# Optimization experiments

Hardware: AMD Instinct MI355X
Metric: run time of the kernel (lower is better)

## Reference

```python
import jax, jax.numpy as jnp
from jax import lax
import numpy as np

D_MODEL = 1024
BATCH = 32
SEQ = 2048
DEPTH = 2

CHUNK = 64
N_BRANCH = 4
D_MIX = 512
LRU_BLOCKS = 8
LRU_BLOCK = D_MIX // LRU_BLOCKS
LRU_CONV = 4
LRU_C = 8.0
SCONV_WIDTH = 3
RWKV_HEAD = 64
RWKV_HEADS = D_MIX // RWKV_HEAD
DECAY_LORA = 64
ICLR_LORA = 64
GATE_LORA = 128
GN_EPS = RWKV_HEAD * 1e-5
ATT_HEAD = 64
ATT_HEADS = D_MIX // ATT_HEAD
LEFT_CHUNKS = 8
BAND = (LEFT_CHUNKS + 1) * CHUNK
REL_CLIP = 128
NEG_INF = -1e30
D_FF = 4 * D_MODEL
D_PLE = 256
ALPHA = (2 * DEPTH) ** 0.25
BETA = (8 * DEPTH) ** -0.25
LN_EPS = 1e-5
COLS_A = 2 * D_MIX
COLS_B = 3 * D_MIX
COLS_C = 3 * D_MIX + DECAY_LORA + ICLR_LORA + GATE_LORA
COLS_D = 3 * D_MIX
IN_COLS = COLS_A + COLS_B + COLS_C + COLS_D
IN_SPLITS = (COLS_A, COLS_A + COLS_B, COLS_A + COLS_B + COLS_C)
RWKV_SPLITS = (D_MIX, 2 * D_MIX, 3 * D_MIX, 3 * D_MIX + DECAY_LORA, 3 * D_MIX + DECAY_LORA + ICLR_LORA)


def layer_norm(x, g, b):
    xf = x.astype(jnp.float32)
    mu = xf.mean(-1, keepdims=True)
    var = jnp.square(xf - mu).mean(-1, keepdims=True)
    return ((xf - mu) * lax.rsqrt(var + LN_EPS) * g + b).astype(x.dtype)


def causal_dwconv(x, w):
    k_width, chans = w.shape
    return lax.conv_general_dilated(x, w[:, None, :], window_strides=(1,), padding=[(k_width - 1, 0)],
                                    dimension_numbers=('NWC', 'WIO', 'NWC'), feature_group_count=chans)


def token_shift(z):
    return jnp.pad(z, ((0, 0), (1, 0), (0, 0)))[:, :-1]


def _linear_combine(left, right):
    a_l, b_l = left
    a_r, b_r = right
    return a_l * a_r, a_r * b_l + b_r


def rglru_branch(xa, ya, conv_w, conv_b, wr, br, wi, bi, lam):
    bsz, seq, _ = xa.shape
    xc = causal_dwconv(xa, conv_w) + conv_b
    xg = xc.reshape(bsz, seq, LRU_BLOCKS, LRU_BLOCK)
    r = jax.nn.sigmoid(jnp.einsum('bsgi,gij->bsgj', xg, wr).reshape(bsz, seq, D_MIX) + br)
    i = jax.nn.sigmoid(jnp.einsum('bsgi,gij->bsgj', xg, wi).reshape(bsz, seq, D_MIX) + bi)
    log_a = -LRU_C * r.astype(jnp.float32) * jax.nn.softplus(-lam.astype(jnp.float32))
    a = jnp.exp(log_a)
    u = (i * xc).astype(jnp.float32) * jnp.sqrt(-jnp.expm1(2.0 * log_a))
    _, h = lax.associative_scan(_linear_combine, (a, u), axis=1)
    return h.astype(xa.dtype) * jax.nn.gelu(ya, approximate=True)


def short_conv_branch(b_gate, c_gate, xh, conv_w):
    return b_gate * causal_dwconv(c_gate * xh, conv_w)


def rwkv7_branch(z, mu, w0, w2, a0, a2, g2, k_k, k_a, r_k, gn_g, gn_b):
    bsz, seq, _ = z.shape
    f32 = jnp.float32
    z = z + (token_shift(z) - z) * mu
    r, k, v, wd, ad, gd = jnp.split(z, RWKV_SPLITS, axis=-1)
    w_log = -jax.nn.softplus(-(w0 + jnp.tanh(wd) @ w2).astype(f32)) - 0.5
    decay = jnp.exp(-jnp.exp(w_log))
    a = jax.nn.sigmoid(a0 + ad @ a2)
    g = jax.nn.sigmoid(gd) @ g2

    def heads(t):
        return t.astype(f32).reshape(bsz, seq, RWKV_HEADS, RWKV_HEAD)

    kk = heads(k * k_k)
    kk = kk / jnp.maximum(jnp.sqrt(jnp.sum(kk * kk, axis=-1, keepdims=True)), 1e-12)
    k = heads(k * (1.0 + (a - 1.0) * k_a))
    r, v, a, decay = heads(r), heads(v), heads(a), heads(decay)

    def time_major(t):
        return jnp.moveaxis(t, 1, 0)

    def step(state, inp):
        r_t, w_t, k_t, v_t, a_t, b_t = inp
        sa = jnp.einsum('bhvk,bhk->bhv', state, a_t)
        state = (state * w_t[:, :, None, :] + sa[..., None] * b_t[:, :, None, :]
                 + v_t[..., None] * k_t[:, :, None, :])
        return state, jnp.einsum('bhvk,bhk->bhv', state, r_t)

    state0 = jnp.zeros((bsz, RWKV_HEADS, RWKV_HEAD, RWKV_HEAD), f32)
    _, o = lax.scan(step, state0, (time_major(r), time_major(decay), time_major(k), time_major(v),
                                   time_major(-kk), time_major(kk * a)))
    o = jnp.moveaxis(o, 0, 1)
    mean = o.mean(-1, keepdims=True)
    var = jnp.square(o - mean).mean(-1, keepdims=True)
    o = ((o - mean) * lax.rsqrt(var + GN_EPS) * gn_g.reshape(RWKV_HEADS, RWKV_HEAD)
         + gn_b.reshape(RWKV_HEADS, RWKV_HEAD))
    o = o + jnp.sum(r * k * r_k, axis=-1, keepdims=True) * v
    return (o.reshape(bsz, seq, D_MIX) * g).astype(z.dtype)


def chunk_attention(q, k, v, rel_bias):
    bsz, seq, _ = q.shape
    n_chunks = seq // CHUNK

    def heads(t):
        return t.reshape(bsz, seq, ATT_HEADS, ATT_HEAD).transpose(0, 2, 1, 3)

    q = heads(q) * (ATT_HEAD ** -0.5)
    pad = ((0, 0), (0, 0), (BAND - CHUNK, 0), (0, 0))
    k = jnp.pad(heads(k), pad)
    v = jnp.pad(heads(v), pad)
    rel = (BAND - CHUNK) + np.arange(CHUNK)[:, None] - np.arange(BAND)[None, :]
    bias = rel_bias[:, np.clip(rel, -REL_CLIP, REL_CLIP) + REL_CLIP].astype(jnp.float32)
    band_offsets = jnp.arange(BAND)

    def one_chunk(c):
        start = c * CHUNK
        qc = lax.dynamic_slice_in_dim(q, start, CHUNK, axis=2)
        kc = lax.dynamic_slice_in_dim(k, start, BAND, axis=2)
        vc = lax.dynamic_slice_in_dim(v, start, BAND, axis=2)
        s = jnp.einsum('bhqd,bhkd->bhqk', qc, kc).astype(jnp.float32) + bias
        valid = (start - (BAND - CHUNK) + band_offsets) >= 0
        s = jnp.where(valid, s, NEG_INF)
        pr = jax.nn.softmax(s, axis=-1).astype(vc.dtype)
        return jnp.einsum('bhqk,bhkd->bhqd', pr, vc)

    o = lax.map(one_chunk, jnp.arange(n_chunks))
    return o.transpose(1, 0, 3, 2, 4).reshape(bsz, seq, D_MIX)


def setup_inputs(seed: int = 0) -> dict:
    key = jax.random.key(seed)
    keys = iter(jax.random.split(key, 48))
    f32 = jnp.float32
    L = DEPTH

    def nrm(shape, scale):
        return jax.random.normal(next(keys), shape, f32) * scale

    x = nrm((BATCH, SEQ, D_MODEL), 1.0)
    p = nrm((DEPTH, BATCH, SEQ, D_PLE), 1.0)
    w_in = nrm((L, D_MODEL, IN_COLS), D_MODEL ** -0.5)
    lru_conv_w = nrm((L, LRU_CONV, D_MIX), LRU_CONV ** -0.5)
    lru_conv_b = nrm((L, D_MIX), 0.01)
    lru_wr = nrm((L, LRU_BLOCKS, LRU_BLOCK, LRU_BLOCK), LRU_BLOCK ** -0.5)
    lru_br = nrm((L, D_MIX), 0.01)
    lru_wi = nrm((L, LRU_BLOCKS, LRU_BLOCK, LRU_BLOCK), LRU_BLOCK ** -0.5)
    lru_bi = nrm((L, D_MIX), 0.01)
    a_pow = jax.random.uniform(next(keys), (L, D_MIX), f32, 0.9, 0.999)
    s_lam = a_pow ** (1.0 / LRU_C)
    lru_lambda = jnp.log(s_lam) - jnp.log1p(-s_lam)
    sconv_w = nrm((L, SCONV_WIDTH, D_MIX), SCONV_WIDTH ** -0.5)
    rwkv_mu = jax.random.uniform(next(keys), (L, COLS_C), f32)
    rwkv_w0 = jax.random.uniform(next(keys), (L, D_MIX), f32, -6.0, -1.0)
    rwkv_w2 = nrm((L, DECAY_LORA, D_MIX), 0.1)
    rwkv_a0 = nrm((L, D_MIX), 0.1)
    rwkv_a2 = nrm((L, ICLR_LORA, D_MIX), ICLR_LORA ** -0.5)
    rwkv_g2 = nrm((L, GATE_LORA, D_MIX), GATE_LORA ** -0.5)
    rwkv_k_k = 0.85 + nrm((L, D_MIX), 0.02)
    rwkv_k_a = 1.0 + nrm((L, D_MIX), 0.02)
    rwkv_r_k = nrm((L, RWKV_HEADS, RWKV_HEAD), 0.1)
    rwkv_gn_g = 1.0 + nrm((L, D_MIX), 0.02)
    rwkv_gn_b = nrm((L, D_MIX), 0.01)
    rel_bias = nrm((ATT_HEADS, 2 * REL_CLIP + 1), 0.5)
    w_branch = nrm((L, N_BRANCH, D_MIX, D_MODEL), D_MIX ** -0.5 * BETA)
    w_gate = nrm((L, N_BRANCH, D_MODEL, D_MODEL), D_MODEL ** -0.5)
    b_gate = nrm((L, N_BRANCH, D_MODEL), 0.01)
    w_out = nrm((L, D_MODEL, D_MODEL), D_MODEL ** -0.5 * BETA)
    ln1_g = 1.0 + nrm((L, D_MODEL), 0.02)
    ln1_b = nrm((L, D_MODEL), 0.01)
    w_ff1 = nrm((L, D_MODEL, D_FF), D_MODEL ** -0.5)
    w_ff2 = nrm((L, D_FF, D_MODEL), D_FF ** -0.5 * BETA)
    w_ple = nrm((L, D_PLE, D_MODEL), D_PLE ** -0.5)
    w_ple_gate = nrm((L, D_MODEL, D_MODEL), D_MODEL ** -0.5)
    b_ple_gate = nrm((L, D_MODEL), 0.01)
    ln2_g = 1.0 + nrm((L, D_MODEL), 0.02)
    ln2_b = nrm((L, D_MODEL), 0.01)
    return {'x': x, 'p': p, 'w_in': w_in,
            'lru_conv_w': lru_conv_w, 'lru_conv_b': lru_conv_b, 'lru_wr': lru_wr, 'lru_br': lru_br,
            'lru_wi': lru_wi, 'lru_bi': lru_bi, 'lru_lambda': lru_lambda,
            'sconv_w': sconv_w,
            'rwkv_mu': rwkv_mu, 'rwkv_w0': rwkv_w0, 'rwkv_w2': rwkv_w2, 'rwkv_a0': rwkv_a0,
            'rwkv_a2': rwkv_a2, 'rwkv_g2': rwkv_g2, 'rwkv_k_k': rwkv_k_k, 'rwkv_k_a': rwkv_k_a,
            'rwkv_r_k': rwkv_r_k, 'rwkv_gn_g': rwkv_gn_g, 'rwkv_gn_b': rwkv_gn_b,
            'rel_bias': rel_bias, 'w_branch': w_branch, 'w_gate': w_gate, 'b_gate': b_gate,
            'w_out': w_out, 'ln1_g': ln1_g, 'ln1_b': ln1_b, 'w_ff1': w_ff1, 'w_ff2': w_ff2,
            'w_ple': w_ple, 'w_ple_gate': w_ple_gate, 'b_ple_gate': b_ple_gate,
            'ln2_g': ln2_g, 'ln2_b': ln2_b}


def reference(x, p, w_in, lru_conv_w, lru_conv_b, lru_wr, lru_br, lru_wi, lru_bi, lru_lambda,
              sconv_w, rwkv_mu, rwkv_w0, rwkv_w2, rwkv_a0, rwkv_a2, rwkv_g2, rwkv_k_k, rwkv_k_a,
              rwkv_r_k, rwkv_gn_g, rwkv_gn_b, rel_bias, w_branch, w_gate, b_gate, w_out, ln1_g, ln1_b,
              w_ff1, w_ff2, w_ple, w_ple_gate, b_ple_gate, ln2_g, ln2_b):
    for l in range(DEPTH):
        h = x @ w_in[l]
        h_a, h_b, h_c, h_d = jnp.split(h, IN_SPLITS, axis=-1)
        xa, ya = jnp.split(h_a, 2, axis=-1)
        y_a = rglru_branch(xa, ya, lru_conv_w[l], lru_conv_b[l], lru_wr[l], lru_br[l],
                           lru_wi[l], lru_bi[l], lru_lambda[l])
        b_g, c_g, xh = jnp.split(h_b, 3, axis=-1)
        y_b = short_conv_branch(b_g, c_g, xh, sconv_w[l])
        y_c = rwkv7_branch(h_c, rwkv_mu[l], rwkv_w0[l], rwkv_w2[l], rwkv_a0[l], rwkv_a2[l], rwkv_g2[l],
                           rwkv_k_k[l], rwkv_k_a[l], rwkv_r_k[l], rwkv_gn_g[l], rwkv_gn_b[l])
        q, k, v = jnp.split(h_d, 3, axis=-1)
        y_d = chunk_attention(q, k, v, rel_bias)
        branches = (y_a, y_b, y_c, y_d)
        merged = jax.nn.sigmoid(x @ w_gate[l, 0] + b_gate[l, 0]) * (branches[0] @ w_branch[l, 0])
        for n in range(1, N_BRANCH):
            merged = merged + jax.nn.sigmoid(x @ w_gate[l, n] + b_gate[l, n]) * (branches[n] @ w_branch[l, n])
        x = layer_norm(ALPHA * x + merged @ w_out[l], ln1_g[l], ln1_b[l])
        ff = jnp.square(jax.nn.relu(x @ w_ff1[l])) @ w_ff2[l]
        ple = (p[l] @ w_ple[l]) * jax.nn.sigmoid(x @ w_ple_gate[l] + b_ple_gate[l])
        x = layer_norm(ALPHA * x + ff + ple, ln2_g[l], ln2_b[l])
    return x
```

## Files before the change

### kernel.hip

```cpp
#include <hip/hip_runtime.h>
#include <hip/hip_cooperative_groups.h>
#include <cstdio>
#include <cstdint>
namespace cg = cooperative_groups;

#ifndef REPK
#define REPK -1
#endif
#ifndef REPN
#define REPN 1
#endif
#ifndef REP_LRU
#define REP_LRU 1
#endif
#ifndef REP_RWKV
#define REP_RWKV 1
#endif
#ifndef REP_SV
#define REP_SV 1
#endif
#ifndef ONE_LAUNCH
#define ONE_LAUNCH 1
#endif

// ... 221 lines not shown
    const char* cA = (const char*)g.A + (size_t)cur.pm * tstepA; const char* cB = (const char*)g.Bt + (size_t)cur.pn * tstepB;
    PG8_STAGE(PG8_SB(0, 0), cB, XB); PG8_STAGE(PG8_SB(0, 1), cB + hstepB, XB); PG8_STAGE(PG8_SA(0, 0), cA, XA); PG8_STAGE(PG8_SA(0, 1), cA + hstepA, XA);
    if (wr == 1) PG8_BAR;
    PG8_WAIT_V(2); PG8_BAR;
    PG8_STAGE(PG8_SB(1, 0), cB + kstep, XB); PG8_STAGE(PG8_SA(1, 0), cA + kstep, XA); PG8_STAGE(PG8_SB(1, 1), cB + hstepB + kstep, XB);
    PG8_WAIT_V(6); PG8_BAR;
    PG8_SCHED;
#pragma unroll
    for (int a = 0; a < 2; ++a)
#pragma unroll
        for (int b = 0; b < 2; ++b)
#pragma unroll
            for (int m = 0; m < 4; ++m)
#pragma unroll
                for (int n = 0; n < 2; ++n) acc[a][b][m][n] = (f32x4){0.f, 0.f, 0.f, 0.f};
    for (;;) {
        const bool has_next = S.next(ui + 1, nxt);
        const char* nA = has_next ? (const char*)g.A + (size_t)nxt.pm * tstepA : cA; const char* nB = has_next ? (const char*)g.Bt + (size_t)nxt.pn * tstepB : cB;
        for (int t = 0; t < nt; t += 2) {
            const bool last = (t == nt - 2);
            const char* a1 = cA + (size_t)(t + 1) * kstep;
            const char* a2 = last ? nA : cA + (size_t)(t + 2) * kstep; const char* b2 = last ? nB : cB + (size_t)(t + 2) * kstep;
            const char* a3 = a2 + kstep; const char* b3 = b2 + kstep;
            PG8_LDB(B0, 0, 0); PG8_LDB(B1, 0, 1); PG8_SCHED; PG8_LDA(At, 0, 0); PG8_STAGE(PG8_SA(1, 1), a1 + hstepA, XA);
            PG8_WAIT_V(8); PG8_WAIT_L(0); PG8_BAR; PG8_MMA(0, 0, At, B0); PG8_MMA(0, 1, At, B1); PG8_BAR; PG8_SCHED;
            PG8_LDA(At, 0, 1); PG8_STAGE(PG8_SB(0, 0), b2, XB); PG8_STAGE(PG8_SB(0, 1), b2 + hstepB, XB); PG8_STAGE(PG8_SA(0, 0), a2, XA);
            PG8_WAIT_V(8); PG8_WAIT_L(0); PG8_BAR; PG8_MMA(1, 0, At, B0); PG8_MMA(1, 1, At, B1); PG8_BAR; PG8_SCHED;
            PG8_LDB(B0, 1, 0); PG8_LDB(B1, 1, 1); PG8_SCHED; PG8_LDA(At, 1, 0); PG8_STAGE(PG8_SA(0, 1), a2 + hstepA, XA);
            PG8_WAIT_V(8); PG8_WAIT_L(0); PG8_BAR; PG8_MMA(0, 0, At, B0); PG8_MMA(0, 1, At, B1); PG8_BAR; PG8_SCHED;
            PG8_LDA(At, 1, 1); PG8_STAGE(PG8_SB(1, 0), b3, XB); PG8_STAGE(PG8_SB(1, 1), b3 + hstepB, XB); PG8_STAGE(PG8_SA(1, 0), a3, XA);
            PG8_WAIT_V(8); PG8_WAIT_L(0); PG8_BAR; PG8_MMA(1, 0, At, B0); PG8_MMA(1, 1, At, B1); PG8_BAR; PG8_SCHED;
        }
        if (wr == 0) PG8_BAR;
        E(acc, cur, wr, wc, fr, fq, lds + 131088 + ldsw);
        if (!has_next) break;
#pragma unroll
        for (int a = 0; a < 2; ++a)
#pragma unroll
            for (int b = 0; b < 2; ++b)
#pragma unroll
                for (int m = 0; m < 4; ++m)
#pragma unroll
                    for (int n = 0; n < 2; ++n) acc[a][b][m][n] = (f32x4){0.f, 0.f, 0.f, 0.f};
        cur = nxt; cA = nA; cB = nB; ++ui;
        if (wr == 1) PG8_BAR;
    }
    PG8_WAIT_V(0);
    PG8_BAR;
#undef PG8_SA
#undef PG8_SB
#undef PG8_STAGE
#undef PG8_LDA
#undef PG8_LDB
#undef PG8_MMA
#undef PG8_WAIT_V
#undef PG8_WAIT_L
#undef PG8_BAR
#undef PG8_SCHED
}
}

#define LDS_BARRIER() do { asm volatile("s_waitcnt lgkmcnt(0)" ::: "memory"); __builtin_amdgcn_s_barrier(); asm volatile("" ::: "memory"); } while (0)

__device__ __forceinline__ void tconv(const int tid_, const int bid_, const int gdim_, float* tile, const float* __restrict__ src, int K, int N, bf16_t* __restrict__ dst, int ldd) {
    const int tn = N / 64, nt = (K / 64) * tn;
    const int r = tid_ >> 3, c = (tid_ & 7) * 8;
    int t = bid_;
    f32x4 a, b;
    if (t < nt) { const f32x4* s = (const f32x4*)(src + (size_t)((t / tn) * 64 + r) * N + (t % tn) * 64 + c); a = s[0]; b = s[1]; }
    for (; t < nt; t += gdim_) {
        const int k0 = (t / tn) * 64, n0 = (t % tn) * 64;
#pragma unroll
        for (int j = 0; j < 4; ++j) { tile[r * 65 + c + j] = a[j]; tile[r * 65 + c + 4 + j] = b[j]; }
        const int t2 = t + gdim_;
        if (t2 < nt) { const f32x4* s = (const f32x4*)(src + (size_t)((t2 / tn) * 64 + r) * N + (t2 % tn) * 64 + c); a = s[0]; b = s[1]; }
        LDS_BARRIER();
        float v[8];
#pragma unroll
        for (int j = 0; j < 8; ++j) v[j] = tile[(c + j) * 65 + r];
        *(u32x4*)(dst + (size_t)(n0 + r) * ldd + k0 + c) = pack8(v);
        LDS_BARRIER();
    }
}
__device__ __forceinline__ void econv(const int tid_, const int bid_, const int gdim_, const float* __restrict__ src, bf16_t* __restrict__ dst, size_t n) {
    const size_t nth = (size_t)gdim_ * 512;
    for (size_t i = ((size_t)bid_ * 512 + tid_) * 8; i < n; i += nth * 8) {
        const f32x4 a = *(const f32x4*)(src + i), b = *(const f32x4*)(src + i + 4);
        float v[8] = {a[0], a[1], a[2], a[3], b[0], b[1], b[2], b[3]};
        *(u32x4*)(dst + i) = pack8(v);
    }
}

__device__ __forceinline__ void ln_phase(const int tid_, const int bid_, const int gdim_, bf16_t* xio, const float* __restrict__ g, const float* __restrict__ b, float* outf) {
    const int lane = tid_ & 63, wid = tid_ >> 6;
    const int nw = gdim_ * 8;
    float gg[16], bb[16];
#pragma unroll
    for (int i = 0; i < 2; ++i)
#pragma unroll
        for (int j = 0; j < 8; ++j) { gg[i * 8 + j] = g[i * 512 + lane * 8 + j]; bb[i * 8 + j] = b[i * 512 + lane * 8 + j]; }
    for (int row = bid_ * 8 + wid; row < MTOK; row += nw) {
        bf16_t* p = xio + (size_t)row * D + lane * 8;
        float v[16]; unpack8(*(const u32x4*)p, v); unpack8(*(const u32x4*)(p + 512), v + 8);
        float s = 0.f;
#pragma unroll
        for (int j = 0; j < 16; ++j) s += v[j];
        const float mean = wave_sum(s) * (1.0f / D);
        float q = 0.f;
#pragma unroll
        for (int j = 0; j < 16; ++j) { const float d = v[j] - mean; q += d * d; }
        const float rstd = __builtin_amdgcn_rsqf(wave_sum(q) * (1.0f / D) + LN_EPS);
#pragma unroll
        for (int j = 0; j < 16; ++j) v[j] = (v[j] - mean) * rstd * gg[j] + bb[j];
        if (!outf) { *(u32x4*)p = pack8(v); *(u32x4*)(p + 512) = pack8(v + 8); }
        else { float* o = outf + (size_t)row * D + lane * 8;
            *(f32x4*)o = (f32x4){v[0], v[1], v[2], v[3]}; *(f32x4*)(o + 4) = (f32x4){v[4], v[5], v[6], v[7]};
            *(f32x4*)(o + 512) = (f32x4){v[8], v[9], v[10], v[11]}; *(f32x4*)(o + 516) = (f32x4){v[12], v[13], v[14], v[15]}; }
    }
}

__device__ __forceinline__ void sconv_phase(const int tid_, const int bid_, const int gdim_, const bf16_t* __restrict__ h, const float* __restrict__ w  , bf16_t* __restrict__ yb) {
    const size_t nth = (size_t)gdim_ * 512;
    for (size_t idx = (size_t)bid_ * 512 + tid_; idx < (size_t)MTOK * 64; idx += nth) {
        const int tok = (int)(idx >> 6), c8 = (int)(idx & 63) * 8, t = tok & (SEQ - 1);
        float acc[8];
#pragma unroll
        for (int j = 0; j < 8; ++j) acc[j] = 0.f;
#pragma unroll
        for (int k = 0; k < 3; ++k) {
            const int tt = t - 2 + k;
            if (tt >= 0) {
                const bf16_t* row = h + (size_t)(tok - 2 + k) * INC + COL_B;
                float cgv[8], xh[8]; unpack8(*(const u32x4*)(row + 512 + c8), cgv); unpack8(*(const u32x4*)(row + 1024 + c8), xh);
                const f32x4 w0 = *(const f32x4*)(w + k * 512 + c8), w1 = *(const f32x4*)(w + k * 512 + c8 + 4);
#pragma unroll
                for (int j = 0; j < 4; ++j) { acc[j] += w0[j] * (cgv[j] * xh[j]); acc[4 + j] += w1[j] * (cgv[4 + j] * xh[4 + j]); }
            }
        }
        float bg[8]; unpack8(*(const u32x4*)(h + (size_t)tok * INC + COL_B + c8), bg);
#pragma unroll
        for (int j = 0; j < 8; ++j) acc[j] *= bg[j];
        *(u32x4*)(yb + (size_t)tok * DMIX + c8) = pack8(acc);
    }
}

__device__ __forceinline__ void vtrans_phase(const int tid_, const int it0, const int gdim_, bf16_t* tile  , const bf16_t* __restrict__ h, bf16_t* __restrict__ vt) {
    const int r = tid_ >> 3, c = (tid_ & 7) * 8;
    int it = it0;
    u32x4 u;
    if (it < BATCH * 8 * 32) { const int bh = it >> 5, tc = it & 31; u = *(const u32x4*)(h + (size_t)((bh >> 3) * SEQ + tc * 64 + r) * INC + COL_D + 1024 + (bh & 7) * 64 + c); }
    for (; it < BATCH * 8 * 32; it += gdim_) {
        const int bh = it >> 5, tc = it & 31;
#pragma unroll
        for (int j = 0; j < 4; ++j) { tile[(c + 2 * j) * 72 + r] = (bf16_t)(u[j] & 0xffffu); tile[(c + 2 * j + 1) * 72 + r] = (bf16_t)(u[j] >> 16); }
        const int i2 = it + gdim_;
        if (i2 < BATCH * 8 * 32) { const int bh2 = i2 >> 5, tc2 = i2 & 31; u = *(const u32x4*)(h + (size_t)((bh2 >> 3) * SEQ + tc2 * 64 + r) * INC + COL_D + 1024 + (bh2 & 7) * 64 + c); }
        LDS_BARRIER();
        *(u32x4*)(vt + (size_t)(bh * 64 + r) * SEQ + tc * 64 + c) = *(const u32x4*)(tile + r * 72 + c);
        LDS_BARRIER();
    }
}

__device__ __forceinline__ void attn_phase(const int tid_, const int bid_, const int gdim_, unsigned char* ldsb, const bf16_t* __restrict__ h, const bf16_t* __restrict__ vt, const float* __restrict__ rel_bias, bf16_t* __restrict__ yd) {
    constexpr float L2E = 1.4426950408889634f;
    float* rb = (float*)(ldsb + 131088);
    for (int i = tid_; i < 8 * 257; i += 512) rb[i] = rel_bias[i] * L2E;
    __syncthreads();
    const int lane = tid_ & 63, wid = __builtin_amdgcn_readfirstlane(tid_ >> 6), lr = lane & 15, quad = lane >> 4;
    const int nw = gdim_ * 8;
// ... 25 lines not shown
        const float cb2 = rbh[256];
        f32x4 oacc[4][4];
#pragma unroll
        for (int qi = 0; qi < 4; ++qi)
#pragma unroll
            for (int dt = 0; dt < 4; ++dt) oacc[qi][dt] = (f32x4){0.f, 0.f, 0.f, 0.f};
        float mrun[4] = {-1e30f, -1e30f, -1e30f, -1e30f}, lsum[4] = {0.f, 0.f, 0.f, 0.f};
        const int kstart = (c > 8 ? c - 8 : 0) * 64, kend = c * 64 + 64;
        const bf16_t* kg = hb + 512 + (size_t)krow * INC + kchunk * 8;
        const bf16_t* vg = vb + (size_t)vrow * SEQ + vchunk * 8;
#define AT_LOAD(buf, kt) do { _Pragma("unroll") for (int i = 0; i < 4; ++i) \
                __builtin_amdgcn_global_load_lds((const unsigned*)(kg + (size_t)((kt) + i * 8) * INC), (LAS unsigned*)(wl + (buf) * 8192 + i * 1024), 16, 0, 0); \
            _Pragma("unroll") for (int i = 0; i < 4; ++i) \
                __builtin_amdgcn_global_load_lds((const unsigned*)(vg + (size_t)i * 16 * SEQ + (kt)), (LAS unsigned*)(wl + (buf) * 8192 + 4096 + i * 1024), 16, 0, 0); } while (0)
#define AT_COMPUTE(buf, kt) do { \
            const bool far_ = ((kt) + 31 + 128 <= q0); \
            const unsigned char* bb_ = wl + (buf) * 8192; \
            bf16x8 kf[2][2], vf[4]; \
            _Pragma("unroll") for (int tt = 0; tt < 2; ++tt) _Pragma("unroll") for (int dh = 0; dh < 2; ++dh) kf[tt][dh] = *(const bf16x8*)(bb_ + koff[tt][dh]); \
            _Pragma("unroll") for (int dt = 0; dt < 4; ++dt) vf[dt] = *(const bf16x8*)(bb_ + voff[dt]); \
            _Pragma("unroll") for (int qi = 0; qi < 4; ++qi) { \
                f32x4 s[2]; \
                _Pragma("unroll") for (int tt = 0; tt < 2; ++tt) { f32x4 a = (f32x4){0.f, 0.f, 0.f, 0.f}; \
                    a = __builtin_amdgcn_mfma_f32_16x16x32_bf16(kf[tt][0], qf[qi][0], a, 0, 0, 0); \
                    a = __builtin_amdgcn_mfma_f32_16x16x32_bf16(kf[tt][1], qf[qi][1], a, 0, 0, 0); s[tt] = a; } \
                float mx = -1e30f; \
                if (far_) { _Pragma("unroll") for (int tt = 0; tt < 2; ++tt) _Pragma("unroll") for (int j = 0; j < 4; ++j) { const float v = s[tt][j] * (0.125f * L2E) + cb2; s[tt][j] = v; mx = fmaxf(mx, v); } } \
                else { const int qpos = q0 + qi * 16 + lr; float bz[8]; \
                    _Pragma("unroll") for (int tt = 0; tt < 2; ++tt) _Pragma("unroll") for (int j = 0; j < 4; ++j) { \
                        int rel = qpos - ((kt) + quad * 8 + tt * 4 + j); rel = rel > 128 ? 128 : (rel < -128 ? -128 : rel); bz[tt * 4 + j] = rbh[rel + 128]; } \
                    _Pragma("unroll") for (int tt = 0; tt < 2; ++tt) _Pragma("unroll") for (int j = 0; j < 4; ++j) { \
                        const float v = s[tt][j] * (0.125f * L2E) + bz[tt * 4 + j]; s[tt][j] = v; mx = fmaxf(mx, v); } } \
                mx = fmaxf(mx, shflx(mx, lane, 16)); mx = fmaxf(mx, shflx(mx, lane, 32)); \
                const float mnew = fmaxf(mrun[qi], mx), sc = __builtin_amdgcn_exp2f(mrun[qi] - mnew); \
                mrun[qi] = mnew; \
                float ps = 0.f; float pv[8]; \
                _Pragma("unroll") for (int tt = 0; tt < 2; ++tt) _Pragma("unroll") for (int j = 0; j < 4; ++j) { const float p = __builtin_amdgcn_exp2f(s[tt][j] - mnew); pv[tt * 4 + j] = p; ps += p; } \
                lsum[qi] = lsum[qi] * sc + ps; \
                const u32x4 pu = pack8(pv); bf16x8 pf; __builtin_memcpy(&pf, &pu, 16); \
                _Pragma("unroll") for (int dt = 0; dt < 4; ++dt) { \
                    f32x4 o = oacc[qi][dt]; \
                    _Pragma("unroll") for (int j = 0; j < 4; ++j) o[j] *= sc; \
                    oacc[qi][dt] = __builtin_amdgcn_mfma_f32_16x16x32_bf16(vf[dt], pf, o, 0, 0, 0); } \
            } } while (0)
        AT_LOAD(0, kstart);
        asm volatile("s_waitcnt vmcnt(8)" ::: "memory");
#pragma unroll
        for (int qi = 0; qi < 4; ++qi)
#pragma unroll
            for (int dh = 0; dh < 2; ++dh) { const int row = qi * 16 + lr; qf[qi][dh] = *(const bf16x8*)(wl + 8192 + row * 128 + (((dh * 4 + quad) ^ (row & 7)) * 16)); }
        asm volatile("s_waitcnt lgkmcnt(0)" ::: "memory");
        for (int kt0 = kstart; kt0 < kend; kt0 += 64) {
            AT_LOAD(1, kt0 + 32);
            asm volatile("s_waitcnt vmcnt(8)" ::: "memory");
            AT_COMPUTE(0, kt0);
            if (kt0 + 64 < kend) { AT_LOAD(0, kt0 + 64); asm volatile("s_waitcnt vmcnt(8)" ::: "memory"); }
            else asm volatile("s_waitcnt vmcnt(0)" ::: "memory");
            AT_COMPUTE(1, kt0 + 32);
        }
#undef AT_LOAD
#undef AT_COMPUTE
#pragma unroll
        for (int qi = 0; qi < 4; ++qi) {
            float l = lsum[qi]; l += shflx(l, lane, 16); l += shflx(l, lane, 32);
            const float inv = __builtin_amdgcn_rcpf(l);
#pragma unroll
            for (int dt = 0; dt < 4; ++dt) {
                u32x2 pk; pk[0] = cvt_pk_bf16(oacc[qi][dt][0] * inv, oacc[qi][dt][1] * inv); pk[1] = cvt_pk_bf16(oacc[qi][dt][2] * inv, oacc[qi][dt][3] * inv);
                *(u32x2*)(wl + (qi * 16 + lr) * 136 + (dt * 16 + quad * 4) * 2) = pk;
            }
        }
        asm volatile("" ::: "memory");
#pragma unroll
        for (int i = 0; i < 8; ++i) {
            const int row = i * 8 + krow;
            *(u32x4*)(yd + (size_t)(b * SEQ + q0 + row) * DMIX + hh * 64 + (lane & 7) * 8) = *(const u32x4*)(wl + row * 136 + (lane & 7) * 16);
        }
    }
    __syncthreads();
}

__device__ __forceinline__ int lru_phase(const int tid_, const int bid_, const int gdim_, unsigned char* lds, const bf16_t* __restrict__ h, const float* __restrict__ conv_w, const float* __restrict__ conv_b,
                          const float* __restrict__ wrp, const float* __restrict__ brp, const float* __restrict__ wip, const float* __restrict__ bip,
                          const float* __restrict__ lam, bf16_t* __restrict__ ya_out, bf16_t* __restrict__ vt) {
    bf16_t* vtile = (bf16_t*)(lds + 131088);
    bf16_t* WrT = (bf16_t*)lds;
    bf16_t* WiT = WrT + 64 * 72;
    bf16_t* xcb = WiT + 64 * 72;
    bf16_t* xraw = xcb + 64 * 72;
    bf16_t* yraw = xraw + 67 * 64 + 64;
    float* xcf = (float*)(yraw + 64 * 64);
    float* abuf = xcf + 4096;
    float* ubuf = abuf + 4096;
    float* ibuf = ubuf + 4096;
    float* hbuf = ibuf + 4096;
    float* gbuf = xcf;
    const int tid = tid_, lane = tid & 63, wid = tid >> 6, lr = lane & 15, quad = lane >> 4;
    int vt_it = bid_; u32x4 vt_u = (u32x4){0u, 0u, 0u, 0u};
    if (vt_it < BATCH * 8 * 32) { const int bh = vt_it >> 5, tcv = vt_it & 31; vt_u = *(const u32x4*)(h + (size_t)((bh >> 3) * SEQ + tcv * 64 + (tid >> 3)) * INC + COL_D + 1024 + (bh & 7) * 64 + (tid & 7) * 8); }
    for (int item = bid_; item < BATCH * 8; item += gdim_) {
        const int b = item >> 3, g = item & 7;
        __syncthreads();
        for (int e = tid; e < 4096; e += 512) { const int i = e >> 6, j = e & 63;
            WrT[j * 72 + i] = f2bf(wrp[(size_t)g * 4096 + e]); WiT[j * 72 + i] = f2bf(wip[(size_t)g * 4096 + e]); }
        const int ch = tid & 63, trow = tid >> 6;
        const int cg_ = g * 64 + ch;
        const float cw0 = conv_w[cg_], cw1 = conv_w[512 + cg_], cw2 = conv_w[1024 + cg_], cw3 = conv_w[1536 + cg_], cb = conv_b[cg_];
        const int r8 = tid >> 3, pc = (tid & 7) * 8;
        const bf16_t* hrow = h + (size_t)(b * SEQ + r8) * INC + COL_A + g * 64 + pc;
        u32x4 xa16 = *(const u32x4*)hrow, ya16 = *(const u32x4*)(hrow + 512), prev16 = (u32x4){0u, 0u, 0u, 0u};
        float hstate = 0.f;
        for (int tc = 0; tc < SEQ / 64; ++tc) {
            const int t0 = tc * 64;
            *(u32x4*)(xraw + (3 + r8) * 64 + pc) = xa16; *(u32x4*)(yraw + r8 * 64 + pc) = ya16;
            if (r8 >= 61) *(u32x4*)(xraw + (r8 - 61) * 64 + pc) = prev16;
            prev16 = xa16;
            if (tc + 1 < SEQ / 64) { const bf16_t* nx = hrow + (size_t)(t0 + 64) * INC; xa16 = *(const u32x4*)nx; ya16 = *(const u32x4*)(nx + 512); }
            const int vt_cur = vt_it;
            if (vt_cur < BATCH * 8 * 32) {
#pragma unroll
                for (int j = 0; j < 4; ++j) { vtile[(pc + 2 * j) * 72 + r8] = (bf16_t)(vt_u[j] & 0xffffu); vtile[(pc + 2 * j + 1) * 72 + r8] = (bf16_t)(vt_u[j] >> 16); }
                vt_it += gdim_;
                if (vt_it < BATCH * 8 * 32) { const int bh = vt_it >> 5, tcv = vt_it & 31; vt_u = *(const u32x4*)(h + (size_t)((bh >> 3) * SEQ + tcv * 64 + r8) * INC + COL_D + 1024 + (bh & 7) * 64 + pc); }
            }
            LDS_BARRIER();
            if (vt_cur < BATCH * 8 * 32) { const int bh = vt_cur >> 5, tcv = vt_cur & 31;
                *(u32x4*)(vt + (size_t)(bh * 64 + r8) * SEQ + tcv * 64 + pc) = *(const u32x4*)(vtile + r8 * 72 + pc); }
#pragma unroll
            for (int i = 0; i < 8; ++i) {
                const int tl = trow + 8 * i;
                const float x3 = bf2f(xraw[tl * 64 + ch]), x2 = bf2f(xraw[(tl + 1) * 64 + ch]), x1 = bf2f(xraw[(tl + 2) * 64 + ch]), x0 = bf2f(xraw[(tl + 3) * 64 + ch]);
                const float xc = cw3 * x0 + cw2 * x1 + cw1 * x2 + cw0 * x3 + cb;
                xcf[tl * 64 + ch] = xc; xcb[tl * 72 + ch] = f2bf(xc);
            }
            LDS_BARRIER();
            {
                const int tt = wid & 3, which = wid >> 2;
                const bf16_t* WT = which ? WiT : WrT;
                const bf16x8 a0 = *(const bf16x8*)(xcb + (tt * 16 + lr) * 72 + quad * 8), a1 = *(const bf16x8*)(xcb + (tt * 16 + lr) * 72 + 32 + quad * 8);
#pragma unroll
                for (int jt = 0; jt < 4; ++jt) {
                    const bf16x8 b0 = *(const bf16x8*)(WT + (jt * 16 + lr) * 72 + quad * 8), b1 = *(const bf16x8*)(WT + (jt * 16 + lr) * 72 + 32 + quad * 8);
                    f32x4 cacc = (f32x4){0.f, 0.f, 0.f, 0.f};
                    cacc = __builtin_amdgcn_mfma_f32_16x16x32_bf16(a0, b0, cacc, 0, 0, 0);
                    cacc = __builtin_amdgcn_mfma_f32_16x16x32_bf16(a1, b1, cacc, 0, 0, 0);
                    const int j = jt * 16 + lr, cj = g * 64 + j;
                    if (which == 0) {
                        const float bias = brp[cj], lm = lam[cj];
                        const float sp = fmaxf(-lm, 0.f) + flog1p_small(fexp(-fabsf(lm)));
#pragma unroll
                        for (int jj = 0; jj < 4; ++jj) {
                            const int tl = tt * 16 + quad * 4 + jj;
                            const float r = sigmoidf_(cacc[jj] + bias);
                            const float la = -8.0f * r * sp;
                            abuf[tl * 64 + j] = fexp(la);
                            ubuf[tl * 64 + j] = __builtin_amdgcn_sqrtf(fneg_expm1(2.0f * la)) * xcf[tl * 64 + j];
                        }
                    } else {
                        const float bias = bip[cj];
#pragma unroll
                        for (int jj = 0; jj < 4; ++jj) { const int tl = tt * 16 + quad * 4 + jj; ibuf[tl * 64 + j] = sigmoidf_(cacc[jj] + bias); }
                    }
                }
            }
            LDS_BARRIER();
            if (wid == 0) {
#pragma unroll 8
                for (int tl = 0; tl < 64; ++tl) { hstate = abuf[tl * 64 + lane] * hstate + ubuf[tl * 64 + lane] * ibuf[tl * 64 + lane]; hbuf[tl * 64 + lane] = hstate; }
            } else {
                for (int e = tid - 64; e < 4096; e += 448) {
                    const float y = bf2f(yraw[e]);
                    gbuf[e] = 0.5f * y * (1.0f + ftanh(0.7978845608028654f * (y + 0.044715f * y * y * y)));
                }
            }
            LDS_BARRIER();
            {
                float o[8];
                const f32x4 h0 = *(const f32x4*)(hbuf + r8 * 64 + pc), h1 = *(const f32x4*)(hbuf + r8 * 64 + pc + 4);
                const f32x4 g0 = *(const f32x4*)(gbuf + r8 * 64 + pc), g1 = *(const f32x4*)(gbuf + r8 * 64 + pc + 4);
#pragma unroll
                for (int j = 0; j < 4; ++j) { o[j] = h0[j] * g0[j]; o[4 + j] = h1[j] * g1[j]; }
                *(u32x4*)(ya_out + (size_t)(b * SEQ + t0 + r8) * DMIX + g * 64 + pc) = pack8(o);
            }
        }
    }
    __syncthreads();
    return vt_it;
}

constexpr int RT = 16, REC = 456;
__device__ __forceinline__ float dpp_x1(float v) { return __int_as_float(__builtin_amdgcn_update_dpp(0, __float_as_int(v), 0xB1, 0xF, 0xF, true)); }
__device__ __forceinline__ float dpp_x2(float v) { return __int_as_float(__builtin_amdgcn_update_dpp(0, __float_as_int(v), 0x4E, 0xF, 0xF, true)); }
__device__ __forceinline__ void rwkv_phase(const int tid_, const int bid_, const int gdim_, unsigned char* lds, const bf16_t* __restrict__ h, const float* __restrict__ mu, const float* __restrict__ w0p, const float* __restrict__ w2p,
                           const float* __restrict__ a0p, const float* __restrict__ a2p, const float* __restrict__ g2p, const float* __restrict__ kkp, const float* __restrict__ kap,
                           const float* __restrict__ rkp, const float* __restrict__ gng, const float* __restrict__ gnb, bf16_t* __restrict__ yc) {
    bf16_t* W2T = (bf16_t*)lds;
    bf16_t* A2T = W2T + 64 * 72;
    bf16_t* G2T = A2T + 64 * 72;
    bf16_t* linb = G2T + 64 * 136;
    float* lo = (float*)(linb + 4 * 4 * 264);
    float* rec = lo + 4 * 4 * 192;
    float* obuf = rec + 2 * RT * REC;
    const int tid = tid_, lane = tid & 63, wid = __builtin_amdgcn_readfirstlane(tid >> 6);
    constexpr int NC = SEQ / RT;
    for (int item = bid_; item < BATCH * 8; item += gdim_) {
        const int b = item >> 3, hh = item & 7, hj = hh * 64 + lane;
        __syncthreads();
        for (int e = tid; e < 4096; e += 512) { const int i = e >> 6, j = e & 63; W2T[j * 72 + i] = f2bf(w2p[i * 512 + hh * 64 + j]); A2T[j * 72 + i] = f2bf(a2p[i * 512 + hh * 64 + j]); }
        for (int e = tid; e < 8192; e += 512) { const int i = e >> 6, j = e & 63; G2T[j * 136 + i] = f2bf(g2p[i * 512 + hh * 64 + j]); }
        __syncthreads();
        if (wid < 4) {
            const int r = lane >> 2, kq = lane & 3, row = wid * 16 + r;
            f32x2 S[8];
#pragma unroll
            for (int i = 0; i < 8; ++i) S[i] = (f32x2){0.f, 0.f};
            LDS_BARRIER();
            for (int c = 0; c < NC; ++c) {
                const float* R0 = rec + (c & 1) * RT * REC + kq * 16;
                float* ob = obuf + (c & 1) * RT * 64 + row;
                f32x4 dt[2][8], up[2][12]; float vv[2]; f32x2 scs[2];
#define RW_LOAD(buf, t) do { const float* Rk = R0 + (t) * REC; _Pragma("unroll") for (int i = 0; i < 4; ++i) { dt[buf][i] = *(const f32x4*)(Rk + 4 * i); dt[buf][4 + i] = *(const f32x4*)(Rk + 64 + 4 * i); } \
                    vv[buf] = Rk[320 - kq * 16 + row]; scs[buf] = *(const f32x2*)(Rk + 448 - kq * 16); \
                    _Pragma("unroll") for (int q = 0; q < 3; ++q) _Pragma("unroll") for (int i = 0; i < 4; ++i) up[buf][q * 4 + i] = *(const f32x4*)(Rk + 128 + q * 64 + 4 * i); } while (0)
                RW_LOAD(0, 0);
#pragma unroll
                for (int t = 0; t < RT; ++t) {
                    const int cb = t & 1;
                    if (t + 1 < RT) RW_LOAD(cb ^ 1, t + 1);
                    const float vval = vv[cb];
                    f32x2 sa0 = (f32x2){0.f, 0.f}, sa1 = (f32x2){0.f, 0.f}, yp0 = (f32x2){0.f, 0.f}, yp1 = (f32x2){0.f, 0.f};
#pragma unroll
                    for (int i = 0; i < 4; ++i) {
                        const f32x4 ah = dt[cb][i], wr = dt[cb][4 + i];
                        sa0 += S[2 * i] * (f32x2){ah[0], ah[1]}; sa1 += S[2 * i + 1] * (f32x2){ah[2], ah[3]};
                        yp0 += S[2 * i] * (f32x2){wr[0], wr[1]}; yp1 += S[2 * i + 1] * (f32x2){wr[2], wr[3]};
                    }
                    sa0 += sa1; yp0 += yp1;
                    float sa = sa0[0] + sa0[1], yp = yp0[0] + yp0[1];
                    sa += dpp_x1(sa); yp += dpp_x1(yp);
                    sa += dpp_x2(sa); yp += dpp_x2(yp);
                    if (kq == 0) ob[t * 64] = yp + sa * scs[cb][0] + vval * scs[cb][1];
                    const f32x2 sav = (f32x2){sa, sa}, vvv = (f32x2){vval, vval};
#pragma unroll
                    for (int i = 0; i < 4; ++i) {
                        const f32x4 dc = up[cb][i], bb = up[cb][4 + i], kp = up[cb][8 + i];
                        S[2 * i] = S[2 * i] * (f32x2){dc[0], dc[1]} + sav * (f32x2){bb[0], bb[1]} + vvv * (f32x2){kp[0], kp[1]};
                        S[2 * i + 1] = S[2 * i + 1] * (f32x2){dc[2], dc[3]} + sav * (f32x2){bb[2], bb[3]} + vvv * (f32x2){kp[2], kp[3]};
                    }
                }
#undef RW_LOAD
                LDS_BARRIER();
            }
        } else {
            const int p = wid - 4, lr = lane & 15, quad = lane >> 4;
            bf16_t* lb = linb + p * 4 * 264;
            float* lop = lo + p * 4 * 192;
            const float mu_r = mu[hj], mu_k = mu[512 + hj], mu_v = mu[1024 + hj];
            float mu_l[4];
#pragma unroll
            for (int q = 0; q < 4; ++q) mu_l[q] = mu[1536 + lane + 64 * q];
            const float w0 = w0p[hj], a0 = a0p[hj], k_k = kkp[hj], k_a = kap[hj], r_k = rkp[hj], gn_g = gng[hj], gn_b = gnb[hj];
            const bf16_t* hC = h + (size_t)b * SEQ * INC + COL_C;
            unsigned zraw[5][7];
#define RW_GLOAD(cn) do { _Pragma("unroll") for (int rw = 0; rw < 5; ++rw) { const int t = (cn) * RT + p * 4 + rw - 1; \
                    const bf16_t* ptr = hC + (size_t)(t < 0 ? 0 : t) * INC; \
                    zraw[rw][0] = ptr[hj]; zraw[rw][1] = ptr[512 + hj]; zraw[rw][2] = ptr[1024 + hj]; \
                    _Pragma("unroll") for (int q = 0; q < 4; ++q) zraw[rw][3 + q] = ptr[1536 + lane + 64 * q]; } } while (0)
// ... 141 lines not shown
__device__ __forceinline__ void xcd_barrier(const XcdBarrier& b, const int tid) {
    asm volatile("s_waitcnt vmcnt(0)" ::: "memory");
    __syncthreads();
    if (tid == 0) {
        unsigned* bar = b.bar;
        __builtin_amdgcn_s_waitcnt(0);
        unsigned nloc = b.st[0], nx = b.st[1];
        if (nloc == 0u) { xcd_barrier_complete(bar, b.x, nloc, nx); b.st[0] = nloc; b.st[1] = nx; }
        const unsigned old = xb_add(&bar[XB_XSUB(b.x)], 1u);
        const unsigned gen = old / nloc;
        if (old + 1u == (gen + 1u) * nloc) {
            __builtin_amdgcn_fence(__ATOMIC_RELEASE, "agent");
            asm volatile("s_waitcnt vmcnt(0)" ::: "memory");
            const unsigned og = xb_add(&bar[XB_TOP], 1u);
            const unsigned tg = og / nx;
            if (og + 1u == (tg + 1u) * nx) xb_add(&bar[XB_TOPGEN], 1u);
            else XB_SPIN(xb_ld(&bar[XB_TOPGEN]) == tg, bar);
            __builtin_amdgcn_fence(__ATOMIC_ACQUIRE, "agent");
            xb_add(&bar[XB_XGEN(b.x)], 1u);
            asm volatile("s_waitcnt vmcnt(0)" ::: "memory");
        } else {
            XB_SPIN(xb_ld(&bar[XB_XGEN(b.x)]) == gen, bar);
            __builtin_amdgcn_fence(__ATOMIC_ACQUIRE, "agent");
            asm volatile("s_waitcnt vmcnt(0)" ::: "memory");
        }
    }
    __syncthreads();
}

constexpr int NPH = 12;
__global__ void __launch_bounds__(512, 2) mega(Params P, int ph_lo, int ph_hi) {
    extern __shared__ __attribute__((aligned(16))) unsigned char shm[];
    LAS unsigned char* lds = (LAS unsigned char*)shm;
    cg::grid_group grid = cg::this_grid();
    const int swid = __builtin_amdgcn_readfirstlane((int)threadIdx.x >> 6);
    volatile LAS unsigned* xst = (volatile LAS unsigned*)(lds + 131072);
    if (threadIdx.x < 2) xst[threadIdx.x] = 0u;
    __syncthreads();
    const XcdBarrier xbar = xcd_barrier_post((unsigned*)(P.ws + WS_BAR), xst);
    unsigned char* ws = P.ws;
    bf16_t* xb = (bf16_t*)(ws + WS_XB);
    bf16_t* wt = (bf16_t*)(ws + WS_WT);
    bf16_t* pb = (bf16_t*)(ws + WS_PB);
    bf16_t* hbuf = (bf16_t*)(ws + WS_H);
    bf16_t* vt = (bf16_t*)(ws + WS_VT);
    bf16_t* pq = hbuf;
    bf16_t* ubuf = hbuf;
    bf16_t* plb = (bf16_t*)(ws + WS_H + 512 * MiB);
    bf16_t* ybase = (bf16_t*)P.out;
    bf16_t* mb = plb;
    for (int ph = ph_lo; ph < ph_hi; ++ph) {
        const int l = ph / NPH, k = ph % NPH;
        const int njobs = (k == 1 || k == 5 || k == 6 || k == 9 || k == 10) ? 1 : (k == 4 ? 4 : (k == 8 ? 2 : 0));
        for (int rep = 0; rep < ((k == REPK) ? REPN : 1); ++rep) {
        int bid_ = blockIdx.x, gdim_ = gridDim.x; asm volatile("" : "+s"(bid_)); asm volatile("" : "+s"(gdim_)); int z_ = 0; asm volatile("" : "+s"(z_));
        int tid_ = (swid << 6) + (int)__builtin_amdgcn_mbcnt_hi(~0u, __builtin_amdgcn_mbcnt_lo(~0u, (unsigned)z_)); asm volatile("" : "+v"(tid_));
        if (njobs) {
            for (int n = 0; n < njobs; ++n) {
                pg8::Epi E; E.mode = 0; E.act = 0; E.ob = nullptr; E.ldo = 0; E.bias = nullptr; E.io2 = nullptr; E.resf = nullptr; E.aux = nullptr;
                pg8::Gemm g; g.M = MTOK; g.A = xb; g.lda = D; g.K = D; g.Bt = wt; g.ldb = D; g.N = D;
                int merge = 0;
                if (k == 1) { E.ob = hbuf; E.ldo = INC; g.Bt = wt + WO_IN; g.N = INC; }
                else if (k == 4) { E.ob = pq + (size_t)n * D; E.ldo = 4 * D; g.A = ybase + (size_t)n * MTOK * DMIX; g.lda = DMIX; g.K = DMIX; g.Bt = wt + WO_B + (size_t)n * D * DMIX; g.ldb = DMIX; }
                else if (k == 5) { E.mode = 3; E.ob = pq; E.ldo = 4 * D; E.bias = P.in[25 + z_] + (size_t)l * 4 * D; E.io2 = mb; g.Bt = wt + WO_G; g.N = 4 * D; merge = 1; }
                else if (k == 6) { E.mode = 2; E.io2 = xb; if (l == 0) E.resf = P.in[0 + z_]; g.A = mb; g.Bt = wt + WO_OUT4; }
                else if (k == 8 && n == 0) { E.act = 1; E.ob = ubuf; E.ldo = DFF; g.Bt = wt + WO_FF1; g.N = DFF; }
                else if (k == 8) { E.ob = plb; E.ldo = D; g.A = pb; g.lda = DPLE; g.K = DPLE; g.Bt = wt + WO_PLE; g.ldb = DPLE; }
                else if (k == 9) { E.mode = 1; E.ob = plb; E.ldo = D; E.bias = P.in[33 + z_] + (size_t)l * D; g.Bt = wt + WO_PLEG; }
                else { E.mode = 2; E.io2 = xb; E.aux = plb; g.A = ubuf; g.lda = DFF; g.K = DFF; g.Bt = wt + WO_FF2; g.ldb = DFF; }
                pg8::StaticOrder S; S.init(g.M, g.N, gdim_, bid_, merge);
                pg8::gemm_phase(tid_, lds, g, S, E);
                __syncthreads();
            }
        } else if (k == 0) {
            float* tile = (float*)shm;
            tconv(tid_, bid_, gdim_, tile, P.in[2 + z_] + (size_t)l * D * INC, D, INC, wt + WO_IN, D);
            for (int n = 0; n < 4; ++n) tconv(tid_, bid_, gdim_, tile, P.in[24 + z_] + ((size_t)l * 4 + n) * D * D, D, D, wt + WO_G + (size_t)n * D * D, D);
            for (int n = 0; n < 4; ++n) tconv(tid_, bid_, gdim_, tile, P.in[23 + z_] + ((size_t)l * 4 + n) * DMIX * D, DMIX, D, wt + WO_B + (size_t)n * D * DMIX, DMIX);
            tconv(tid_, bid_, gdim_, tile, P.in[26 + z_] + (size_t)l * D * D, D, D, wt + WO_OUT4, D);
            tconv(tid_, bid_, gdim_, tile, P.in[29 + z_] + (size_t)l * D * DFF, D, DFF, wt + WO_FF1, D);
            tconv(tid_, bid_, gdim_, tile, P.in[30 + z_] + (size_t)l * DFF * D, DFF, D, wt + WO_FF2, DFF);
            tconv(tid_, bid_, gdim_, tile, P.in[31 + z_] + (size_t)l * DPLE * D, DPLE, D, wt + WO_PLE, DPLE);
            tconv(tid_, bid_, gdim_, tile, P.in[32 + z_] + (size_t)l * D * D, D, D, wt + WO_PLEG, D);
            econv(tid_, bid_, gdim_, P.in[1 + z_] + (size_t)l * MTOK * DPLE, pb, (size_t)MTOK * DPLE);
            if (l == 0) econv(tid_, bid_, gdim_, P.in[0 + z_], xb, (size_t)MTOK * D);
        } else if (k == 2) {
            int vt_next = bid_;
            for (int r2 = 0; r2 < REP_LRU; ++r2) { int t2_ = tid_, b2_ = bid_; asm volatile("" : "+v"(t2_)); asm volatile("" : "+s"(b2_));
            vt_next = lru_phase(t2_, b2_, gdim_, shm, hbuf, P.in[3 + z_] + (size_t)l * 4 * DMIX, P.in[4 + z_] + (size_t)l * DMIX, P.in[5 + z_] + (size_t)l * 8 * 4096, P.in[6 + z_] + (size_t)l * DMIX,
                      P.in[7 + z_] + (size_t)l * 8 * 4096, P.in[8 + z_] + (size_t)l * DMIX, P.in[9 + z_] + (size_t)l * DMIX, ybase, vt);
            }
            for (int r2 = 0; r2 < REP_RWKV; ++r2) { int t2_ = tid_, b2_ = bid_; asm volatile("" : "+v"(t2_)); asm volatile("" : "+s"(b2_));
            rwkv_phase(t2_, b2_, gdim_, shm, hbuf, P.in[11 + z_] + (size_t)l * 1792, P.in[12 + z_] + (size_t)l * DMIX, P.in[13 + z_] + (size_t)l * 64 * DMIX, P.in[14 + z_] + (size_t)l * DMIX,
                       P.in[15 + z_] + (size_t)l * 64 * DMIX, P.in[16 + z_] + (size_t)l * 128 * DMIX, P.in[17 + z_] + (size_t)l * DMIX, P.in[18 + z_] + (size_t)l * DMIX,
                       P.in[19 + z_] + (size_t)l * DMIX, P.in[20 + z_] + (size_t)l * DMIX, P.in[21 + z_] + (size_t)l * DMIX, ybase + (size_t)2 * MTOK * DMIX);
            }
            for (int r2 = 0; r2 < REP_SV; ++r2) { int t2_ = tid_, b2_ = bid_; asm volatile("" : "+v"(t2_)); asm volatile("" : "+s"(b2_));
            sconv_phase(t2_, b2_, gdim_, hbuf, P.in[10 + z_] + (size_t)l * 3 * DMIX, ybase + (size_t)1 * MTOK * DMIX);
            vtrans_phase(t2_, vt_next, gdim_, (bf16_t*)shm, hbuf, vt);
            }
        } else if (k == 3) {
            attn_phase(tid_, bid_, gdim_, shm, hbuf, vt, P.in[22 + z_], ybase + (size_t)3 * MTOK * DMIX);
        } else if (k == 7) {
            ln_phase(tid_, bid_, gdim_, xb, P.in[27 + z_] + (size_t)l * D, P.in[28 + z_] + (size_t)l * D, nullptr);
        } else {
            ln_phase(tid_, bid_, gdim_, xb, P.in[34 + z_] + (size_t)l * D, P.in[35 + z_] + (size_t)l * D, l == DEPTH - 1 ? P.out : nullptr);
        }
        }
        if (ph + 1 < ph_hi) { if (ph == ph_lo) { asm volatile("s_waitcnt vmcnt(0) lgkmcnt(0)" ::: "memory"); grid.sync(); } else { int zb_ = 0; asm volatile("" : "+s"(zb_)); const int tb_ = (swid << 6) + (int)__builtin_amdgcn_mbcnt_hi(~0u, __builtin_amdgcn_mbcnt_lo(~0u, (unsigned)zb_)); xcd_barrier(xbar, tb_); } }
    }
}

extern "C" void kernel_launch(void* const* d_in, const int* in_sizes, int n_in, void* d_out, int out_size, void* d_ws, size_t ws_size, hipStream_t stream) {
    static int grid = 0;
    if (grid == 0) {
        int dev = 0, cus = 0, per_cu = 0;
        hipGetDevice(&dev);
        hipDeviceGetAttribute(&cus, hipDeviceAttributeMultiprocessorCount, dev);
        hipFuncSetAttribute((const void*)mega, hipFuncAttributeMaxDynamicSharedMemorySize, LDS_BYTES);
        hipOccupancyMaxActiveBlocksPerMultiprocessor(&per_cu, (const void*)mega, 512, LDS_BYTES);
        if (per_cu < 1) { fprintf(stderr, "kernel_launch: occupancy query says %d blocks/CU\n", per_cu); per_cu = 1; }
        (void)hipGetLastError();
        grid = cus * 1;
        if (n_in != 36 || ws_size < 1013 * MiB) fprintf(stderr, "kernel_launch: unexpected n_in %d / ws_size %zu\n", n_in, ws_size);
    }
    (void)hipMemsetAsync((char*)d_ws + WS_BAR, 0, XCD_BAR_WORDS * sizeof(unsigned), stream);
    Params p{};
    for (int i = 0; i < 36; ++i) p.in[i] = (const float*)d_in[i];
    p.out = (float*)d_out; p.ws = (unsigned char*)d_ws;
#if ONE_LAUNCH
    int lo = 0, hi = DEPTH * NPH;
    void* args[] = {&p, &lo, &hi};
    hipError_t e = hipLaunchCooperativeKernel((const void*)mega, dim3(grid), dim3(512), args, LDS_BYTES, stream);
    if (e != hipSuccess) fprintf(stderr, "cooperative launch failed: %s (grid %d)\n", hipGetErrorString(e), grid);
#else
    for (int ph = 0; ph < DEPTH * NPH; ++ph) hipLaunchKernelGGL(mega, dim3(grid), dim3(512), LDS_BYTES, stream, p, ph, ph + 1);
#endif
}
```

Measured before the change: 9.603 ms.

## Interleave short-conv branch into LRU scan loop to overlap memory work

Removes the separate short-convolution phase and computes its outputs inside the RG-LRU chunk loop, with loads issued early and compute placed after the sequential scan. A tail loop finishes any remaining short-conv items. The intent is to hide the short-conv's memory traffic behind the latency-bound LRU recurrence. This adds register pressure to the LRU loop. The elementwise convert helper also switches to 32-bit indexing, which lowers index arithmetic cost but relies on sizes fitting in int.

```diff
diff --git a/kernel.hip b/kernel.hip
--- a/kernel.hip
+++ b/kernel.hip
@@ -327,9 +327,9 @@
         LDS_BARRIER();
     }
 }
-__device__ __forceinline__ void econv(const int tid_, const int bid_, const int gdim_, const float* __restrict__ src, bf16_t* __restrict__ dst, size_t n) {
-    const size_t nth = (size_t)gdim_ * 512;
-    for (size_t i = ((size_t)bid_ * 512 + tid_) * 8; i < n; i += nth * 8) {
+__device__ __forceinline__ void econv(const int tid_, const int bid_, const int gdim_, const float* __restrict__ src, bf16_t* __restrict__ dst, int n) {
+    const int nth = gdim_ * 512 * 8;
+    for (int i = (bid_ * 512 + tid_) * 8; i < n; i += nth) {
         const f32x4 a = *(const f32x4*)(src + i), b = *(const f32x4*)(src + i + 4);
         float v[8] = {a[0], a[1], a[2], a[3], b[0], b[1], b[2], b[3]};
         *(u32x4*)(dst + i) = pack8(v);
@@ -521,7 +521,7 @@
 
 __device__ __forceinline__ int lru_phase(const int tid_, const int bid_, const int gdim_, unsigned char* lds, const bf16_t* __restrict__ h, const float* __restrict__ conv_w, const float* __restrict__ conv_b,
                           const float* __restrict__ wrp, const float* __restrict__ brp, const float* __restrict__ wip, const float* __restrict__ bip,
-                          const float* __restrict__ lam, bf16_t* __restrict__ ya_out, bf16_t* __restrict__ vt) {
+                          const float* __restrict__ lam, bf16_t* __restrict__ ya_out, bf16_t* __restrict__ vt, const float* __restrict__ scw  , bf16_t* __restrict__ yb_out) {
     bf16_t* vtile = (bf16_t*)(lds + 131088);
     bf16_t* WrT = (bf16_t*)lds;
     bf16_t* WiT = WrT + 64 * 72;
@@ -535,6 +535,7 @@
     float* hbuf = ibuf + 4096;
     float* gbuf = xcf;
     const int tid = tid_, lane = tid & 63, wid = tid >> 6, lr = lane & 15, quad = lane >> 4;
+    const int sc_nth = gdim_ * 512; int sc_idx = bid_ * 512 + tid;
     int vt_it = bid_; u32x4 vt_u = (u32x4){0u, 0u, 0u, 0u};
     if (vt_it < BATCH * 8 * 32) { const int bh = vt_it >> 5, tcv = vt_it & 31; vt_u = *(const u32x4*)(h + (size_t)((bh >> 3) * SEQ + tcv * 64 + (tid >> 3)) * INC + COL_D + 1024 + (bh & 7) * 64 + (tid & 7) * 8); }
     for (int item = bid_; item < BATCH * 8; item += gdim_) {
@@ -555,6 +556,14 @@
             if (r8 >= 61) *(u32x4*)(xraw + (r8 - 61) * 64 + pc) = prev16;
             prev16 = xa16;
             if (tc + 1 < SEQ / 64) { const bf16_t* nx = hrow + (size_t)(t0 + 64) * INC; xa16 = *(const u32x4*)nx; ya16 = *(const u32x4*)(nx + 512); }
+            const bool sc_ok = sc_idx < MTOK * 64;
+            const int sc_tok = sc_idx >> 6, sc_c8 = (sc_idx & 63) * 8, sc_t = sc_tok & (SEQ - 1);
+            u32x4 sc_bg, sc_c[3], sc_x[3];
+            if (sc_ok) {
+                sc_bg = *(const u32x4*)(h + (size_t)sc_tok * INC + COL_B + sc_c8);
+#pragma unroll
+                for (int k = 0; k < 3; ++k) { const bf16_t* row = h + (size_t)(sc_tok - (sc_t - 2 + k >= 0 ? 2 - k : 0)) * INC + COL_B; sc_c[k] = *(const u32x4*)(row + 512 + sc_c8); sc_x[k] = *(const u32x4*)(row + 1024 + sc_c8); }
+            }
             const int vt_cur = vt_it;
             if (vt_cur < BATCH * 8 * 32) {
 #pragma unroll
@@ -621,7 +630,45 @@
                 for (int j = 0; j < 4; ++j) { o[j] = h0[j] * g0[j]; o[4 + j] = h1[j] * g1[j]; }
                 *(u32x4*)(ya_out + (size_t)(b * SEQ + t0 + r8) * DMIX + g * 64 + pc) = pack8(o);
             }
-        }
+            if (sc_ok) {
+                float acc[8], bg[8];
+#pragma unroll
+                for (int j = 0; j < 8; ++j) acc[j] = 0.f;
+#pragma unroll
+                for (int k = 0; k < 3; ++k) {
+                    const float mk = (sc_t - 2 + k >= 0) ? 1.f : 0.f;
+                    float cgv[8], xh[8]; unpack8(sc_c[k], cgv); unpack8(sc_x[k], xh);
+                    const f32x4 w0 = *(const f32x4*)(scw + k * 512 + sc_c8), w1 = *(const f32x4*)(scw + k * 512 + sc_c8 + 4);
+#pragma unroll
+                    for (int j = 0; j < 4; ++j) { acc[j] += (mk * w0[j]) * (cgv[j] * xh[j]); acc[4 + j] += (mk * w1[j]) * (cgv[4 + j] * xh[4 + j]); }
+                }
+                unpack8(sc_bg, bg);
+#pragma unroll
+                for (int j = 0; j < 8; ++j) acc[j] *= bg[j];
+                *(u32x4*)(yb_out + (size_t)sc_tok * DMIX + sc_c8) = pack8(acc);
+            }
+            sc_idx += sc_nth;
+        }
+    }
+    for (; sc_idx < MTOK * 64; sc_idx += sc_nth) {
+        const int tok = sc_idx >> 6, c8 = (sc_idx & 63) * 8, t = tok & (SEQ - 1);
+        float acc[8], bg[8];
+#pragma unroll
+        for (int j = 0; j < 8; ++j) acc[j] = 0.f;
+#pragma unroll
+        for (int k = 0; k < 3; ++k) {
+            if (t - 2 + k >= 0) {
+                const bf16_t* row = h + (size_t)(tok - 2 + k) * INC + COL_B;
+                float cgv[8], xh[8]; unpack8(*(const u32x4*)(row + 512 + c8), cgv); unpack8(*(const u32x4*)(row + 1024 + c8), xh);
+                const f32x4 w0 = *(const f32x4*)(scw + k * 512 + c8), w1 = *(const f32x4*)(scw + k * 512 + c8 + 4);
+#pragma unroll
+                for (int j = 0; j < 4; ++j) { acc[j] += w0[j] * (cgv[j] * xh[j]); acc[4 + j] += w1[j] * (cgv[4 + j] * xh[4 + j]); }
+            }
+        }
+        unpack8(*(const u32x4*)(h + (size_t)tok * INC + COL_B + c8), bg);
+#pragma unroll
+        for (int j = 0; j < 8; ++j) acc[j] *= bg[j];
+        *(u32x4*)(yb_out + (size_t)tok * DMIX + c8) = pack8(acc);
     }
     __syncthreads();
     return vt_it;
@@ -929,13 +976,13 @@
             tconv(tid_, bid_, gdim_, tile, P.in[30 + z_] + (size_t)l * DFF * D, DFF, D, wt + WO_FF2, DFF);
             tconv(tid_, bid_, gdim_, tile, P.in[31 + z_] + (size_t)l * DPLE * D, DPLE, D, wt + WO_PLE, DPLE);
             tconv(tid_, bid_, gdim_, tile, P.in[32 + z_] + (size_t)l * D * D, D, D, wt + WO_PLEG, D);
-            econv(tid_, bid_, gdim_, P.in[1 + z_] + (size_t)l * MTOK * DPLE, pb, (size_t)MTOK * DPLE);
-            if (l == 0) econv(tid_, bid_, gdim_, P.in[0 + z_], xb, (size_t)MTOK * D);
+            econv(tid_, bid_, gdim_, P.in[1 + z_] + (size_t)l * MTOK * DPLE, pb, MTOK * DPLE);
+            if (l == 0) econv(tid_, bid_, gdim_, P.in[0 + z_], xb, MTOK * D);
         } else if (k == 2) {
             int vt_next = bid_;
             for (int r2 = 0; r2 < REP_LRU; ++r2) { int t2_ = tid_, b2_ = bid_; asm volatile("" : "+v"(t2_)); asm volatile("" : "+s"(b2_));
             vt_next = lru_phase(t2_, b2_, gdim_, shm, hbuf, P.in[3 + z_] + (size_t)l * 4 * DMIX, P.in[4 + z_] + (size_t)l * DMIX, P.in[5 + z_] + (size_t)l * 8 * 4096, P.in[6 + z_] + (size_t)l * DMIX,
-                      P.in[7 + z_] + (size_t)l * 8 * 4096, P.in[8 + z_] + (size_t)l * DMIX, P.in[9 + z_] + (size_t)l * DMIX, ybase, vt);
+                      P.in[7 + z_] + (size_t)l * 8 * 4096, P.in[8 + z_] + (size_t)l * DMIX, P.in[9 + z_] + (size_t)l * DMIX, ybase, vt, P.in[10 + z_] + (size_t)l * 3 * DMIX, ybase + (size_t)1 * MTOK * DMIX);
             }
             for (int r2 = 0; r2 < REP_RWKV; ++r2) { int t2_ = tid_, b2_ = bid_; asm volatile("" : "+v"(t2_)); asm volatile("" : "+s"(b2_));
             rwkv_phase(t2_, b2_, gdim_, shm, hbuf, P.in[11 + z_] + (size_t)l * 1792, P.in[12 + z_] + (size_t)l * DMIX, P.in[13 + z_] + (size_t)l * 64 * DMIX, P.in[14 + z_] + (size_t)l * DMIX,
@@ -943,7 +990,6 @@
                        P.in[19 + z_] + (size_t)l * DMIX, P.in[20 + z_] + (size_t)l * DMIX, P.in[21 + z_] + (size_t)l * DMIX, ybase + (size_t)2 * MTOK * DMIX);
             }
             for (int r2 = 0; r2 < REP_SV; ++r2) { int t2_ = tid_, b2_ = bid_; asm volatile("" : "+v"(t2_)); asm volatile("" : "+s"(b2_));
-            sconv_phase(t2_, b2_, gdim_, hbuf, P.in[10 + z_] + (size_t)l * 3 * DMIX, ybase + (size_t)1 * MTOK * DMIX);
             vtrans_phase(t2_, vt_next, gdim_, (bf16_t*)shm, hbuf, vt);
             }
         } else if (k == 3) {
```

Result: no change. 9.536 ms (-0.7%).
